# Kernel tuning notes

Measured on AMD Instinct MI355X. Metric: run time of the kernel, lower is better.

The kernel has to match this reference:

```python
"""Hybrid decoder layer (post-norm, DeepNorm residual scaling).

Each layer: one combined input projection of x feeds two causal token mixers and
their sigmoid gates. Mixer A is multi-head latent attention with low-rank
compressed KV and a decoupled rotary key. Mixer B is LongNet-style dilated
sliding-window attention with ALiBi; patterns (128,1),(512,4),(2048,16) are
merged per position using their softmax denominators. Each branch is projected
to D_MODEL, the branches are merged by per-channel sigmoid gates and passed
through one output projection. Then x <- LN(alpha*x + mixer(x)), followed by a
squared-ReLU MLP sublayer x <- LN(alpha*x + mlp(x)).

Inputs: x (BATCH, SEQ, D_MODEL) float32 plus per-layer parameters stacked on a
leading DEPTH axis. Output: (BATCH, SEQ, D_MODEL).
"""
import jax, jax.numpy as jnp
from jax import lax

D_MODEL = 1024
BATCH = 16
SEQ = 2048
DEPTH = 1

MLA_HEADS = 8
MLA_NOPE = 64
MLA_ROPE = 32
MLA_V = 64
Q_LORA = 384
KV_LORA = 256
ROPE_THETA = 10000.0
MLA_QK = MLA_NOPE + MLA_ROPE
MLA_WIDTH = MLA_HEADS * MLA_V

DIL_HEADS = 8
DIL_HEAD_DIM = 64
DIL_PATTERNS = ((128, 1), (512, 4), (2048, 16))
DIL_WIDTH = DIL_HEADS * DIL_HEAD_DIM

BLOCK = 128
N_BRANCH = 2
D_FF = 4 * D_MODEL
LN_EPS = 1e-5
RMS_EPS = 1e-6
NEG = -1e30
ALPHA = (2 * DEPTH) ** 0.25
BETA = (8 * DEPTH) ** -0.25

SPLITS = (Q_LORA,
          Q_LORA + KV_LORA,
          Q_LORA + KV_LORA + MLA_ROPE,
          Q_LORA + KV_LORA + MLA_ROPE + 3 * DIL_WIDTH)
IN_WIDTH = Q_LORA + KV_LORA + MLA_ROPE + 3 * DIL_WIDTH + N_BRANCH * D_MODEL


def layer_norm(x, g, b):
    xf = x.astype(jnp.float32)
    mu = jnp.mean(xf, axis=-1, keepdims=True)
    var = jnp.mean(jnp.square(xf - mu), axis=-1, keepdims=True)
    y = (xf - mu) * lax.rsqrt(var + LN_EPS) * g.astype(jnp.float32) + b.astype(jnp.float32)
    return y.astype(x.dtype)


def rms_norm(x, g):
    xf = x.astype(jnp.float32)
    y = xf * lax.rsqrt(jnp.mean(jnp.square(xf), axis=-1, keepdims=True) + RMS_EPS)
    return (y * g.astype(jnp.float32)).astype(x.dtype)


def apply_rope(t, pos):
    half = t.shape[-1] // 2
    inv = jnp.power(ROPE_THETA, -jnp.arange(half, dtype=jnp.float32) / half)
    ang = pos.astype(jnp.float32)[:, None] * inv[None, :]
    cos = jnp.cos(ang)[None, :, None, :]
    sin = jnp.sin(ang)[None, :, None, :]
    tf = t.astype(jnp.float32)
    t1, t2 = tf[..., :half], tf[..., half:]
    return jnp.concatenate([t1 * cos - t2 * sin, t1 * sin + t2 * cos], axis=-1).astype(t.dtype)


def alibi_slopes(n):
    return jnp.asarray([2.0 ** (-8.0 * (i + 1) / n) for i in range(n)], dtype=jnp.float32)


def mla_attention(q_a, kv_a, k_r, g_q_a, w_uq, g_kv_a, w_ukv):
    B, S, _ = q_a.shape
    pos = jnp.arange(S)
    q = (rms_norm(q_a, g_q_a) @ w_uq).reshape(B, S, MLA_HEADS, MLA_QK)
    q = jnp.concatenate([q[..., :MLA_NOPE], apply_rope(q[..., MLA_NOPE:], pos)], axis=-1)
    kv = (rms_norm(kv_a, g_kv_a) @ w_ukv).reshape(B, S, MLA_HEADS, MLA_NOPE + MLA_V)
    k_rope = apply_rope(k_r[:, :, None, :], pos)
    k = jnp.concatenate([kv[..., :MLA_NOPE],
                         jnp.broadcast_to(k_rope, (B, S, MLA_HEADS, MLA_ROPE))], axis=-1)
    v = kv[..., MLA_NOPE:]
    scale = MLA_QK ** -0.5
    nb = S // BLOCK
    q_blocks = q.reshape(B, nb, BLOCK, MLA_HEADS, MLA_QK).transpose(1, 0, 2, 3, 4)
    kpos = jnp.arange(S)

    def one_block(args):
        qb, i = args
        s = jnp.einsum('bqhd,bkhd->bhqk', qb, k).astype(jnp.float32) * scale
        qpos = i * BLOCK + jnp.arange(BLOCK)
        s = jnp.where((kpos[None, :] <= qpos[:, None])[None, None], s, NEG)
        p = jax.nn.softmax(s, axis=-1).astype(v.dtype)
        return jnp.einsum('bhqk,bkhd->bqhd', p, v)

    o = lax.map(one_block, (q_blocks, jnp.arange(nb)))
    return o.transpose(1, 0, 2, 3, 4).reshape(B, S, MLA_WIDTH)


def dilated_pattern(q, k, v, window, dilation, slopes):
    B, S, H, Dh = q.shape
    L = S // dilation
    J = window // dilation
    C = min(BLOCK, L)
    nb = -(-L // C)
    Lp = nb * C

    def to_classes(t):
        t = t.reshape(B, L, dilation, H, Dh).transpose(0, 2, 1, 3, 4)
        t = jnp.pad(t, ((0, 0), (0, 0), (0, Lp - L), (0, 0), (0, 0)))
        return t.reshape(B, dilation, nb, C, H, Dh)

    def with_prev(t):
        prev = jnp.pad(t, ((0, 0), (0, 0), (1, 0), (0, 0), (0, 0), (0, 0)))[:, :, :-1]
        return jnp.concatenate([prev, t], axis=3)

    def from_classes(t):
        X = t.shape[-1]
        t = t.reshape(B, dilation, Lp, H, X)[:, :, :L]
        return t.transpose(0, 2, 1, 3, 4).reshape(B, S, H, X)

    qc = to_classes(q)
    kc = with_prev(to_classes(k))
    vc = with_prev(to_classes(v))
    s = jnp.einsum('brnqhd,brnkhd->brnhqk', qc, kc).astype(jnp.float32) * (Dh ** -0.5)
    qi = jnp.arange(C)[:, None] + C
    ki = jnp.arange(2 * C)[None, :]
    dist = qi - ki
    valid = (dist >= 0) & (dist <= J)
    key_exists = (jnp.arange(nb)[:, None] > 0) | (jnp.arange(2 * C)[None, :] >= C)
    mask = valid[None] & key_exists[:, None, :]
    bias = -slopes[:, None, None] * (dilation * dist).astype(jnp.float32)[None]
    s = jnp.where(mask[None, None, :, None], s + bias, NEG)
    m = jnp.max(s, axis=-1)
    p = jnp.exp(s - m[..., None])
    den = jnp.sum(p, axis=-1)
    o = jnp.einsum('brnhqk,brnkhd->brnqhd', p, vc.astype(jnp.float32))
    den_t = den.transpose(0, 1, 2, 4, 3)[..., None]
    m_t = m.transpose(0, 1, 2, 4, 3)[..., None]
    return from_classes(o / den_t), from_classes(m_t), from_classes(den_t)


def dilated_attention(q, k, v):
    slopes = alibi_slopes(DIL_HEADS)
    res = [dilated_pattern(q, k, v, w, d, slopes) for (w, d) in DIL_PATTERNS]
    m_all = res[0][1]
    for r in res[1:]:
        m_all = jnp.maximum(m_all, r[1])
    num = 0.0
    tot = 0.0
    for o, m, den in res:
        wgt = den * jnp.exp(m - m_all)
        num = num + wgt * o
        tot = tot + wgt
    return (num / tot).astype(q.dtype)


def hybrid_layer(x, w_in, b_gate, g_q_a, w_uq, g_kv_a, w_ukv, w_o_mla, w_o_dil,
                 w_out, ln1_g, ln1_b, w_ff1, w_ff2, ln2_g, ln2_b):
    B, S, D = x.shape
    proj = x @ w_in
    q_a, kv_a, k_r, qkv_d, gates = jnp.split(proj, SPLITS, axis=-1)
    y_a = mla_attention(q_a, kv_a, k_r, g_q_a, w_uq, g_kv_a, w_ukv) @ w_o_mla
    qkv_d = qkv_d.reshape(B, S, 3, DIL_HEADS, DIL_HEAD_DIM)
    o_b = dilated_attention(qkv_d[:, :, 0], qkv_d[:, :, 1], qkv_d[:, :, 2])
    y_b = o_b.reshape(B, S, DIL_WIDTH) @ w_o_dil
    g = jax.nn.sigmoid(gates.reshape(B, S, N_BRANCH, D) + b_gate)
    mixed = (g[:, :, 0] * y_a + g[:, :, 1] * y_b) @ w_out
    h = layer_norm(ALPHA * x + mixed, ln1_g, ln1_b)
    f = jnp.square(jax.nn.relu(h @ w_ff1)) @ w_ff2
    return layer_norm(ALPHA * h + f, ln2_g, ln2_b)


def setup_inputs(seed: int = 0) -> dict:
    key = jax.random.key(seed)
    ks = jax.random.split(key, 20)
    f32 = jnp.float32

    def nrm(k, shape, fan_in, scale=1.0):
        return jax.random.normal(k, shape, f32) * (fan_in ** -0.5) * scale

    def gain(k, shape):
        return 1.0 + 0.02 * jax.random.normal(k, shape, f32)

    def small(k, shape):
        return 0.02 * jax.random.normal(k, shape, f32)

    L_ = DEPTH
    return {
        'x': jax.random.normal(ks[0], (BATCH, SEQ, D_MODEL), f32),
        'w_in': nrm(ks[1], (L_, D_MODEL, IN_WIDTH), D_MODEL),
        'b_gate': small(ks[2], (L_, N_BRANCH, D_MODEL)),
        'g_q_a': gain(ks[3], (L_, Q_LORA)),
        'w_uq': nrm(ks[4], (L_, Q_LORA, MLA_HEADS * MLA_QK), Q_LORA),
        'g_kv_a': gain(ks[5], (L_, KV_LORA)),
        'w_ukv': nrm(ks[6], (L_, KV_LORA, MLA_HEADS * (MLA_NOPE + MLA_V)), KV_LORA),
        'w_o_mla': nrm(ks[7], (L_, MLA_WIDTH, D_MODEL), MLA_WIDTH, BETA),
        'w_o_dil': nrm(ks[8], (L_, DIL_WIDTH, D_MODEL), DIL_WIDTH, BETA),
        'w_out': nrm(ks[9], (L_, D_MODEL, D_MODEL), D_MODEL, BETA),
        'ln1_g': gain(ks[10], (L_, D_MODEL)),
        'ln1_b': small(ks[11], (L_, D_MODEL)),
        'w_ff1': nrm(ks[12], (L_, D_MODEL, D_FF), D_MODEL, BETA),
        'w_ff2': nrm(ks[13], (L_, D_FF, D_MODEL), D_FF, BETA),
        'ln2_g': gain(ks[14], (L_, D_MODEL)),
        'ln2_b': small(ks[15], (L_, D_MODEL)),
    }


def reference(x, w_in, b_gate, g_q_a, w_uq, g_kv_a, w_ukv, w_o_mla, w_o_dil,
              w_out, ln1_g, ln1_b, w_ff1, w_ff2, ln2_g, ln2_b):
    for l in range(DEPTH):
        x = hybrid_layer(x, w_in[l], b_gate[l], g_q_a[l], w_uq[l], g_kv_a[l], w_ukv[l],
                         w_o_mla[l], w_o_dil[l], w_out[l], ln1_g[l], ln1_b[l],
                         w_ff1[l], w_ff2[l], ln2_g[l], ln2_b[l])
    return x
```

## Files before the change

### kernel.hip

```cpp
#include <hip/hip_runtime.h>
#include <hip/hip_cooperative_groups.h>
#include <cstdio>
#include <cstdint>
namespace cg = cooperative_groups;

#define LAS __attribute__((address_space(3)))
typedef unsigned short bf16_t;
typedef float f32x4 __attribute__((ext_vector_type(4)));
typedef unsigned u32x4 __attribute__((ext_vector_type(4)));
typedef unsigned u32x2 __attribute__((ext_vector_type(2)));

constexpr int BATCH = 16, SEQ = 2048, DM = 1024, M = BATCH * SEQ;
constexpr int NH = 8;
constexpr int QLORA = 384, KVLORA = 256, ROPE = 32, NOPE = 64, VD = 64, QK = 96;
constexpr int NIN = 4352;
constexpr int PSW = 768, QKVDW = 1536, GATEW = 2048;
constexpr int DFF = 4096;
constexpr float LN_EPS = 1e-5f, RMS_EPS = 1e-6f;
constexpr float ALPHA = 1.189207115002721f;
constexpr float LOG2E = 1.4426950408889634f;
constexpr float QSCALE = 0.10206207261596577f * LOG2E;

constexpr size_t MiB = 1u << 20;
constexpr size_t WS_WIN = 2 * MiB;
constexpr size_t WS_WUQ = 11 * MiB;
constexpr size_t WS_WUKV = 12 * MiB;
constexpr size_t WS_WOAB = 13 * MiB;
constexpr size_t WS_WOUT = 15 * MiB;
constexpr size_t WS_WFF1 = 17 * MiB;
constexpr size_t WS_WFF2 = 25 * MiB;
constexpr size_t WS_ROPE = 33 * MiB;
constexpr size_t WS_SUMSQ = 33 * MiB + 512 * 1024;
constexpr size_t WS_PS = 34 * MiB;
constexpr size_t WS_QKVD = 82 * MiB;
constexpr size_t WS_GATES = 178 * MiB;
constexpr size_t WS_XB = 306 * MiB;
constexpr size_t WS_KV = 370 * MiB;
constexpr size_t WS_OAB = 434 * MiB;
constexpr size_t WS_KR = 498 * MiB;
constexpr size_t WS_HID = 34 * MiB;
constexpr size_t WS_END = 500 * MiB;

__device__ __forceinline__ float bf2f(bf16_t v) { return __uint_as_float((unsigned)v << 16); }
__device__ __forceinline__ unsigned f2bf(float f) { unsigned u = __float_as_uint(f); return (u + 0x7fffu + ((u >> 16) & 1u)) >> 16; }
__device__ __forceinline__ unsigned pk2(float lo, float hi) { return f2bf(lo) | (f2bf(hi) << 16); }
__device__ __forceinline__ float lo16(unsigned u) { return __uint_as_float(u << 16); }
__device__ __forceinline__ float hi16(unsigned u) { return __uint_as_float(u & 0xffff0000u); }
__device__ __forceinline__ float wave_sum(float v) {
#pragma unroll
    for (int o = 1; o < 64; o <<= 1) v += __shfl_xor(v, o);
    return v;
}

struct Args { const float* in[16]; float* out; unsigned char* ws; int ph_lo, ph_hi; };

__device__ __forceinline__ int lane_id() { int t = threadIdx.x; asm volatile("" : "+v"(t)); return t & 63; }
__device__ __forceinline__ long gt_id() { return (long)blockIdx.x * 512 + threadIdx.x; }
struct Ctx {
    int wave, gw, ngw; long ngt;
    const float *x, *w_in, *b_gate, *g_q_a, *w_uq, *g_kv_a, *w_ukv, *w_o_mla, *w_o_dil, *w_out, *ln1_g, *ln1_b, *w_ff1, *w_ff2, *ln2_g, *ln2_b;
    float* out; unsigned char* ws;
    bf16_t *WIN, *WUQ, *WUKV, *WOAB, *WOUT, *WFF1, *WFF2, *PS, *QKVD, *GATES, *XB, *Q, *MIXIN, *KV, *T, *HB, *OAB, *KR, *HID;
    float* ROPET; float* SUMSQ;
};

__device__ __forceinline__ void transpose_item(const float* W, int Nsrc, int src_n0, const float* kscale, bf16_t* WT, int K, int dst_n0, int k0, LAS float* scr, int lane) {
#pragma unroll 8
    for (int i = 0; i < 32; ++i) {
        const int kk = 2 * i + (lane >> 5);
        float v = 0.f;
        if (src_n0 >= 0) { v = W[(size_t)(k0 + kk) * Nsrc + src_n0 + (lane & 31)]; if (kscale) v *= kscale[k0 + kk]; }
        scr[kk * 33 + (lane & 31)] = v;
    }
    asm volatile("s_waitcnt lgkmcnt(0)" ::: "memory");
    const int c = lane & 7;
#pragma unroll
    for (int j = 0; j < 4; ++j) {
        const int n = (lane >> 3) + 8 * j; const LAS float* s = scr + (8 * c) * 33 + n;
        u32x4 o; o.x = pk2(s[0 * 33], s[1 * 33]); o.y = pk2(s[2 * 33], s[3 * 33]); o.z = pk2(s[4 * 33], s[5 * 33]); o.w = pk2(s[6 * 33], s[7 * 33]);
        *(u32x4*)(WT + (size_t)(dst_n0 + n) * K + k0 + 8 * c) = o;
    }
    asm volatile("s_waitcnt lgkmcnt(0)" ::: "memory");
}
__device__ __forceinline__ bool tr_matrix(int& r, const float* W, int K, int Nsrc, int Ndst, bool in_map, const float* kscale, bf16_t* WT, int dst_row_off, LAS float* scr, int lane) {
    const int nblk = Ndst / 32, items = (K / 64) * nblk;
    if (r >= items) { r -= items; return false; }
    const int kb = r / nblk, nb = r % nblk, n0 = nb * 32;
    int src = n0;
    if (in_map) src = (n0 < 672) ? n0 : (n0 < 768 ? -1 : n0 - 96);
    transpose_item(W, Nsrc, src, kscale, WT, K, dst_row_off + n0, kb * 64, scr, lane);
    return true;
}
__device__ __forceinline__ void p0_prologue(Ctx& C, LAS unsigned char* lds) {
    LAS float* scr = (LAS float*)(lds + C.wave * 16384);
    constexpr int NITEMS = 16 * 136 + 6 * 24 + 4 * 32 + 8 * 32 + 8 * 32 + 16 * 32 + 16 * 128 + 64 * 32;
    for (int it = C.gw; it < NITEMS; it += C.ngw) {
        int r = it;
        if (tr_matrix(r, C.w_in, 1024, 4256, NIN, true, nullptr, C.WIN, 0, scr, lane_id())) continue;
        if (tr_matrix(r, C.w_uq, QLORA, 768, 768, false, C.g_q_a, C.WUQ, 0, scr, lane_id())) continue;
        if (tr_matrix(r, C.w_ukv, KVLORA, 1024, 1024, false, C.g_kv_a, C.WUKV, 0, scr, lane_id())) continue;
        if (tr_matrix(r, C.w_o_mla, 512, 1024, 1024, false, nullptr, C.WOAB, 0, scr, lane_id())) continue;
        if (tr_matrix(r, C.w_o_dil, 512, 1024, 1024, false, nullptr, C.WOAB, 1024, scr, lane_id())) continue;
        if (tr_matrix(r, C.w_out, 1024, 1024, 1024, false, nullptr, C.WOUT, 0, scr, lane_id())) continue;
        if (tr_matrix(r, C.w_ff1, 1024, 4096, 4096, false, nullptr, C.WFF1, 0, scr, lane_id())) continue;
        tr_matrix(r, C.w_ff2, 4096, 1024, 1024, false, nullptr, C.WFF2, 0, scr, lane_id());
    }
    {
        const f32x4* xs = (const f32x4*)C.x; u32x2* xd = (u32x2*)C.XB; const long n4 = (long)M * DM / 4;
        for (long i = gt_id(); i < n4; i += C.ngt) { const f32x4 v = xs[i]; u32x2 o; o.x = pk2(v.x, v.y); o.y = pk2(v.z, v.w); xd[i] = o; }
    }
    for (long i = gt_id(); i < SEQ * 16; i += C.ngt) {
        const int pos = (int)(i >> 4), j = (int)(i & 15);
        const float inv = powf(10000.0f, -(float)j / 16.0f); const float ang = (float)pos * inv;
        C.ROPET[2 * i] = cosf(ang); C.ROPET[2 * i + 1] = sinf(ang);
    }
    for (long i = gt_id(); i < (long)M * 2; i += C.ngt) C.SUMSQ[i] = 0.f;
}

template <class F> __device__ __forceinline__ void naive_gemm(Ctx& C, const bf16_t* A, int lda, const bf16_t* Bt, int ldb, int Mr, int N, int K, F epi) {
    const int n4 = N / 4; const long total = (long)Mr * n4;
    for (long idx = gt_id(); idx < total; idx += C.ngt) {
        const int m = (int)(idx / n4), n0 = (int)(idx % n4) * 4;
        float a0 = 0.f, a1 = 0.f, a2 = 0.f, a3 = 0.f, ss = 0.f;
        const bf16_t* ar = A + (size_t)m * lda; const bf16_t* br = Bt + (size_t)n0 * ldb;
        for (int k = 0; k < K; k += 8) {
            const u32x4 av = *(const u32x4*)(ar + k);
            const u32x4 b0 = *(const u32x4*)(br + k), b1 = *(const u32x4*)(br + ldb + k), b2 = *(const u32x4*)(br + 2 * ldb + k), b3 = *(const u32x4*)(br + 3 * ldb + k);
#pragma unroll
            for (int e = 0; e < 4; ++e) {
                const float al = lo16(av[e]), ah = hi16(av[e]);
                ss += al * al + ah * ah;
                a0 += al * lo16(b0[e]) + ah * hi16(b0[e]); a1 += al * lo16(b1[e]) + ah * hi16(b1[e]);
                a2 += al * lo16(b2[e]) + ah * hi16(b2[e]); a3 += al * lo16(b3[e]) + ah * hi16(b3[e]);
            }
        }
        epi(m, n0, a0, a1, a2, a3, ss);
    }
}
__device__ __forceinline__ float sigmoidf_(float v) { return 1.0f / (1.0f + __expf(-v)); }

__device__ __forceinline__ void p1_naive(Ctx& C) {
    naive_gemm(C, C.XB, DM, C.WIN, DM, M, NIN, DM, [&](int m, int n0, float a0, float a1, float a2, float a3, float) {
        u32x2 o;
        if (n0 < PSW) { o.x = pk2(a0, a1); o.y = pk2(a2, a3); *(u32x2*)(C.PS + (size_t)m * PSW + n0) = o; }
        else if (n0 < PSW + QKVDW) { o.x = pk2(a0, a1); o.y = pk2(a2, a3); *(u32x2*)(C.QKVD + (size_t)m * QKVDW + (n0 - PSW)) = o; }
        else { const int g = n0 - PSW - QKVDW; const f32x4 b = *(const f32x4*)(C.b_gate + g);
            o.x = pk2(sigmoidf_(a0 + b.x), sigmoidf_(a1 + b.y)); o.y = pk2(sigmoidf_(a2 + b.z), sigmoidf_(a3 + b.w)); *(u32x2*)(C.GATES + (size_t)m * GATEW + g) = o; }
    });
}
__device__ __forceinline__ void p2_naive(Ctx& C) {
    naive_gemm(C, C.PS, PSW, C.WUQ, QLORA, M, 768, QLORA, [&](int m, int n0, float a0, float a1, float a2, float a3, float ss) {
        const float rs = rsqrtf(ss * (1.0f / QLORA) + RMS_EPS) * QSCALE;
        u32x2 o; o.x = pk2(a0 * rs, a1 * rs); o.y = pk2(a2 * rs, a3 * rs); *(u32x2*)(C.Q + (size_t)m * 768 + n0) = o;
    });
    naive_gemm(C, C.PS + QLORA, PSW, C.WUKV, KVLORA, M, 1024, KVLORA, [&](int m, int n0, float a0, float a1, float a2, float a3, float ss) {
        const float rs = rsqrtf(ss * (1.0f / KVLORA) + RMS_EPS);
        u32x2 o; o.x = pk2(a0 * rs, a1 * rs); o.y = pk2(a2 * rs, a3 * rs); *(u32x2*)(C.KV + (size_t)m * 1024 + n0) = o;
    });
    for (long idx = gt_id(); idx < (long)M * 16; idx += C.ngt) {
        const int m = (int)(idx >> 4), j = (int)(idx & 15), pos = m % SEQ;
        const float c = C.ROPET[2 * (pos * 16 + j)], s = C.ROPET[2 * (pos * 16 + j) + 1];
        const float t1 = bf2f(C.PS[(size_t)m * PSW + 640 + j]), t2 = bf2f(C.PS[(size_t)m * PSW + 656 + j]);
        C.KR[(size_t)m * 32 + j] = (bf16_t)f2bf(t1 * c - t2 * s); C.KR[(size_t)m * 32 + 16 + j] = (bf16_t)f2bf(t1 * s + t2 * c);
    }
}
__device__ __forceinline__ void p2b_naive_qrope(Ctx& C) {
    for (long idx = gt_id(); idx < (long)M * NH * 16; idx += C.ngt) {
        const int j = (int)(idx & 15), h = (int)((idx >> 4) & 7), m = (int)(idx >> 7), pos = m % SEQ;
        const float c = C.ROPET[2 * (pos * 16 + j)], s = C.ROPET[2 * (pos * 16 + j) + 1];
        bf16_t* p = C.Q + (size_t)m * 768 + h * 96 + 64 + j;
        const float t1 = bf2f(p[0]), t2 = bf2f(p[16]);
        p[0] = (bf16_t)f2bf(t1 * c - t2 * s); p[16] = (bf16_t)f2bf(t1 * s + t2 * c);
    }
}

__device__ __forceinline__ void p3_naive_mla(Ctx& C) {
    for (long idx = gt_id(); idx < (long)BATCH * NH * SEQ; idx += C.ngt) {
        const int q = (int)(idx % SEQ), h = (int)((idx / SEQ) % NH), b = (int)(idx / (SEQ * NH));
        const size_t m = (size_t)b * SEQ + q;
        u32x4 qv[12];
#pragma unroll
        for (int i = 0; i < 12; ++i) qv[i] = *(const u32x4*)(C.Q + m * 768 + h * 96 + i * 8);
        float o[64];
#pragma unroll
        for (int d = 0; d < 64; ++d) o[d] = 0.f;
        float mx = -1e30f, l = 0.f;
        const int kmax = __builtin_amdgcn_readfirstlane(q | 63);
        for (int k = 0; k <= kmax; ++k) {
            const size_t mk = (size_t)b * SEQ + k;
            const bf16_t* kp = C.KV + mk * 1024 + h * 128; const bf16_t* rp = C.KR + mk * 32;
            float s = 0.f;
#pragma unroll
            for (int i = 0; i < 8; ++i) { const u32x4 kv = *(const u32x4*)(kp + i * 8);
#pragma unroll
                for (int e = 0; e < 4; ++e) s += lo16(qv[i][e]) * lo16(kv[e]) + hi16(qv[i][e]) * hi16(kv[e]); }
#pragma unroll
            for (int i = 0; i < 4; ++i) { const u32x4 kv = *(const u32x4*)(rp + i * 8);
#pragma unroll
                for (int e = 0; e < 4; ++e) s += lo16(qv[8 + i][e]) * lo16(kv[e]) + hi16(qv[8 + i][e]) * hi16(kv[e]); }
            if (k <= q) {
                const float mn = fmaxf(mx, s), f = exp2f(mx - mn), p = exp2f(s - mn);
                l = l * f + p; mx = mn;
#pragma unroll
                for (int i = 0; i < 8; ++i) { const u32x4 vv = *(const u32x4*)(kp + 64 + i * 8);
#pragma unroll
                    for (int e = 0; e < 4; ++e) { o[i * 8 + 2 * e] = o[i * 8 + 2 * e] * f + p * lo16(vv[e]); o[i * 8 + 2 * e + 1] = o[i * 8 + 2 * e + 1] * f + p * hi16(vv[e]); } }
            }
        }
        const float il = 1.0f / l;
        bf16_t* op = C.OAB + m * 512 + h * 64;
#pragma unroll
        for (int i = 0; i < 8; ++i) { u32x4 w; w.x = pk2(o[i * 8] * il, o[i * 8 + 1] * il); w.y = pk2(o[i * 8 + 2] * il, o[i * 8 + 3] * il); w.z = pk2(o[i * 8 + 4] * il, o[i * 8 + 5] * il); w.w = pk2(o[i * 8 + 6] * il, o[i * 8 + 7] * il); *(u32x4*)(op + i * 8) = w; }
    }
}
__device__ __forceinline__ void p3_naive_dil(Ctx& C) {
    for (long idx = gt_id(); idx < (long)BATCH * NH * SEQ; idx += C.ngt) {
        const int t = (int)(idx % SEQ), h = (int)((idx / SEQ) % NH), b = (int)(idx / (SEQ * NH));
        const size_t m = (size_t)b * SEQ + t;
        const float slope = exp2f(-(float)(h + 1));
        u32x4 qv[8];
#pragma unroll
        for (int i = 0; i < 8; ++i) qv[i] = *(const u32x4*)(C.QKVD + m * QKVDW + h * 64 + i * 8);
        float num[64];
#pragma unroll
        for (int d = 0; d < 64; ++d) num[d] = 0.f;
        float m_all = -1e30f, tot = 0.f;
        for (int p = 0; p < 3; ++p) {
            const int dil = (p == 0) ? 1 : (p == 1 ? 4 : 16);
            float o[64];
#pragma unroll
            for (int d = 0; d < 64; ++d) o[d] = 0.f;
            float mx = -1e30f, l = 0.f;
            for (int j = 0; j <= 128; ++j) {
                const int tk = t - j * dil; if (tk < 0) break;
                const bf16_t* kp = C.QKVD + ((size_t)b * SEQ + tk) * QKVDW + 512 + h * 64;
                float s = 0.f;
#pragma unroll
                for (int i = 0; i < 8; ++i) { const u32x4 kv = *(const u32x4*)(kp + i * 8);
#pragma unroll
                    for (int e = 0; e < 4; ++e) s += lo16(qv[i][e]) * lo16(kv[e]) + hi16(qv[i][e]) * hi16(kv[e]); }
                s = s * 0.125f - slope * (float)(dil * j);
                const float mn = fmaxf(mx, s), f = __expf(mx - mn), pe = __expf(s - mn);
                l = l * f + pe; mx = mn;
#pragma unroll
                for (int i = 0; i < 8; ++i) { const u32x4 vv = *(const u32x4*)(kp + 512 + i * 8);
#pragma unroll
                    for (int e = 0; e < 4; ++e) { o[i * 8 + 2 * e] = o[i * 8 + 2 * e] * f + pe * lo16(vv[e]); o[i * 8 + 2 * e + 1] = o[i * 8 + 2 * e + 1] * f + pe * hi16(vv[e]); } }
            }
            const float mn = fmaxf(m_all, mx), fa = __expf(m_all - mn), fb = __expf(mx - mn);
            tot = tot * fa + l * fb; m_all = mn;
#pragma unroll
            for (int d = 0; d < 64; ++d) num[d] = num[d] * fa + o[d] * fb;
        }
        const float it = 1.0f / tot;
        bf16_t* op = C.OAB + ((size_t)M + m) * 512 + h * 64;
#pragma unroll
        for (int i = 0; i < 8; ++i) { u32x4 w; w.x = pk2(num[i * 8] * it, num[i * 8 + 1] * it); w.y = pk2(num[i * 8 + 2] * it, num[i * 8 + 3] * it); w.z = pk2(num[i * 8 + 4] * it, num[i * 8 + 5] * it); w.w = pk2(num[i * 8 + 6] * it, num[i * 8 + 7] * it); *(u32x4*)(op + i * 8) = w; }
    }
}
__device__ __forceinline__ void p4_naive(Ctx& C) {
    naive_gemm(C, C.OAB, 512, C.WOAB, 512, M, 1024, 512, [&](int m, int n0, float a0, float a1, float a2, float a3, float) {
        const u32x2 g = *(const u32x2*)(C.GATES + (size_t)m * GATEW + n0);
// ... 297 lines not shown
#pragma unroll
                for (int bj = 0; bj < 2; ++bj)
#pragma unroll
                    for (int n = 0; n < 2; ++n) *(f32x4*)(out + off + bj * HALF + n * 16) = bs[mm][bj][n] * ALPHA + acc[ai][bj][m][n]; }
            asm volatile("" ::: "memory");
          }
    }
};
struct EpiSqRelu {
    static constexpr bool PERM = true;
    bf16_t* H;
    __device__ __forceinline__ void operator()(const AccT& acc, const Unit& u, int wr, int wc, int fr, int fq) const {
        const int row0 = u.pm * BM + wr * 64 + fr, col0 = u.pn * BM + wc * 32 + 8 * fq;
#pragma unroll
        for (int ai = 0; ai < 2; ++ai)
#pragma unroll
            for (int m = 0; m < 4; ++m) { bf16_t* rowp = H + (size_t)(row0 + ai * HALF + m * 16) * DFF + col0;
#pragma unroll
                for (int bj = 0; bj < 2; ++bj) { f32x4 v0 = acc[ai][bj][m][0], v1 = acc[ai][bj][m][1];
#pragma unroll
                    for (int e = 0; e < 4; ++e) { const float a = fmaxf(v0[e], 0.f), b = fmaxf(v1[e], 0.f); v0[e] = a * a; v1[e] = b * b; }
                    *(u32x4*)(rowp + bj * HALF) = pack8(v0, v1); } }
    }
};
}

namespace fa {
typedef short bf16x8 __attribute__((ext_vector_type(8)));
typedef short s16x4 __attribute__((ext_vector_type(4)));
typedef short v4i16_t __attribute__((ext_vector_type(4)));
typedef float f32x16 __attribute__((ext_vector_type(16)));
constexpr int VBUF = 4096;
__device__ __forceinline__ s16x4 vtr(LAS const unsigned char* p) { return __builtin_bit_cast(s16x4, __builtin_amdgcn_ds_read_tr16_b64_v4i16((LAS v4i16_t*)p)); }
__device__ __forceinline__ unsigned cvtpk(float lo, float hi) { unsigned r; asm volatile("v_cvt_pk_bf16_f32 %0, %1, %2" : "=v"(r) : "v"(lo), "v"(hi)); return r; }
struct State { f32x16 o0, o1; float m, l; };
__device__ __forceinline__ void st_init(State& st) { st.o0 = f32x16{}; st.o1 = f32x16{}; st.m = -1e30f; st.l = 0.f; }
__device__ __forceinline__ void v_store(LAS unsigned char* vb, const u32x4 (&vr)[4], int lane) {
#pragma unroll
    for (int i = 0; i < 4; ++i) { const int key = (i * 64 + lane) >> 3, c = lane & 7; *(LAS u32x4*)(vb + (c >> 2) * 2048 + key * 64 + (c & 3) * 16) = vr[i]; }
}
__device__ __forceinline__ void softmax_pv(State& st, f32x16& t, LAS const unsigned char* vb, int lane) {
    float mx = fmaxf(fmaxf(t[0], t[1]), fmaxf(t[2], t[3]));
#pragma unroll
    for (int r = 4; r < 16; r += 4) mx = fmaxf(mx, fmaxf(fmaxf(t[r], t[r + 1]), fmaxf(t[r + 2], t[r + 3])));
    mx = fmaxf(mx, __shfl_xor(mx, 32));
    const float mn = fmaxf(st.m, mx);
    if (__any(mn > st.m)) { const float sc = __builtin_amdgcn_exp2f(st.m - mn); st.l *= sc; st.o0 *= sc; st.o1 *= sc; st.m = mn; }
    float sum = 0.f;
#pragma unroll
    for (int r = 0; r < 16; ++r) { t[r] = __builtin_amdgcn_exp2f(t[r] - mn); sum += t[r]; }
    st.l += sum;
    u32x4 w0, w1;
    w0.x = cvtpk(t[0], t[1]); w0.y = cvtpk(t[2], t[3]); w0.z = cvtpk(t[4], t[5]); w0.w = cvtpk(t[6], t[7]);
    w1.x = cvtpk(t[8], t[9]); w1.y = cvtpk(t[10], t[11]); w1.z = cvtpk(t[12], t[13]); w1.w = cvtpk(t[14], t[15]);
    const bf16x8 pf0 = __builtin_bit_cast(bf16x8, w0), pf1 = __builtin_bit_cast(bf16x8, w1);
    LAS const unsigned char* vp = vb + (4 * (lane >> 5) + ((lane & 15) >> 2)) * 64 + (16 * ((lane >> 4) & 1) + 4 * (lane & 3)) * 2;
#define FA_VF(d0, s) ([&]() { const s16x4 a = vtr(vp + (d0) * 2048 + (s) * 1024), b = vtr(vp + (d0) * 2048 + (s) * 1024 + 512); return (bf16x8){a[0], a[1], a[2], a[3], b[0], b[1], b[2], b[3]}; }())
    const bf16x8 v00 = FA_VF(0, 0), v01 = FA_VF(0, 1), v10 = FA_VF(1, 0), v11 = FA_VF(1, 1);
#undef FA_VF
    st.o0 = __builtin_amdgcn_mfma_f32_32x32x16_bf16(v00, pf0, st.o0, 0, 0, 0);
    st.o1 = __builtin_amdgcn_mfma_f32_32x32x16_bf16(v10, pf0, st.o1, 0, 0, 0);
    st.o0 = __builtin_amdgcn_mfma_f32_32x32x16_bf16(v01, pf1, st.o0, 0, 0, 0);
    st.o1 = __builtin_amdgcn_mfma_f32_32x32x16_bf16(v11, pf1, st.o1, 0, 0, 0);
}
__device__ __forceinline__ void o_store(State& st, bf16_t* orow, int lane) {
    const float lt = st.l + __shfl_xor(st.l, 32); const float il = 1.0f / lt; const int hi = lane >> 5;
#pragma unroll
    for (int rr = 0; rr < 4; ++rr) {
        u32x2 a, b; a.x = cvtpk(st.o0[4 * rr] * il, st.o0[4 * rr + 1] * il); a.y = cvtpk(st.o0[4 * rr + 2] * il, st.o0[4 * rr + 3] * il);
        b.x = cvtpk(st.o1[4 * rr] * il, st.o1[4 * rr + 1] * il); b.y = cvtpk(st.o1[4 * rr + 2] * il, st.o1[4 * rr + 3] * il);
        *(u32x2*)(orow + 8 * rr + 4 * hi) = a; *(u32x2*)(orow + 32 + 8 * rr + 4 * hi) = b;
    }
}
__device__ __forceinline__ void mla_item(const bf16_t* Q, const bf16_t* KV, const bf16_t* KR, bf16_t* O, int b, int h, int qt, LAS unsigned char* vl, int lane) {
    const int r32 = lane & 31, hi = lane >> 5;
    const size_t mq = (size_t)b * SEQ + 32 * qt + r32;
    bf16x8 qf[6];
#pragma unroll
    for (int ds = 0; ds < 6; ++ds) qf[ds] = *(const bf16x8*)(Q + mq * 768 + h * 96 + 16 * ds + 8 * hi);
    State st; st_init(st);
    bf16x8 kn[6]; u32x4 vr[4];
#define MLA_LOAD(kt) do { const size_t mk_ = (size_t)b * SEQ + 32 * (kt) + r32; \
        _Pragma("unroll") for (int ds = 0; ds < 4; ++ds) kn[ds] = *(const bf16x8*)(KV + mk_ * 1024 + h * 128 + 16 * ds + 8 * hi); \
        _Pragma("unroll") for (int e = 0; e < 2; ++e) kn[4 + e] = *(const bf16x8*)(KR + mk_ * 32 + 16 * e + 8 * hi); \
        _Pragma("unroll") for (int i = 0; i < 4; ++i) vr[i] = *(const u32x4*)(KV + ((size_t)b * SEQ + 32 * (kt) + ((i * 64 + lane) >> 3)) * 1024 + h * 128 + 64 + (lane & 7) * 8); } while (0)
    MLA_LOAD(0);
    v_store(vl, vr, lane);
    for (int kt = 0; kt <= qt; ++kt) {
        bf16x8 kf[6];
#pragma unroll
        for (int ds = 0; ds < 6; ++ds) kf[ds] = kn[ds];
        if (kt < qt) MLA_LOAD(kt + 1);
        f32x16 s = f32x16{};
#pragma unroll
        for (int ds = 0; ds < 6; ++ds) s = __builtin_amdgcn_mfma_f32_32x32x16_bf16(kf[ds], qf[ds], s, 0, 0, 0);
        if (kt == qt) {
#pragma unroll
            for (int r = 0; r < 16; ++r) { const int key = (r & 3) + 8 * (r >> 2) + 4 * hi; if (key > r32) s[r] = -INFINITY; }
        }
        asm volatile("" ::: "memory");
        softmax_pv(st, s, vl + (kt & 1) * VBUF, lane);
        asm volatile("" ::: "memory");
        if (kt < qt) v_store(vl + ((kt + 1) & 1) * VBUF, vr, lane);
    }
#undef MLA_LOAD
    o_store(st, O + mq * 512 + h * 64, lane);
}
__device__ __forceinline__ void dil_item(const bf16_t* QKVD, bf16_t* O, int b, int h, int r, int pb, LAS unsigned char* vl, int lane) {
    const int r32 = lane & 31, hi = lane >> 5;
    const size_t mq = (size_t)b * SEQ + 4 * (32 * pb + r32) + r;
    bf16x8 qf[4];
#pragma unroll
    for (int ds = 0; ds < 4; ++ds) qf[ds] = *(const bf16x8*)(QKVD + mq * QKVDW + h * 64 + 16 * ds + 8 * hi);
    const float slope2 = __builtin_amdgcn_exp2f(-(float)(h + 1)) * LOG2E;
    constexpr float C1 = 0.125f * LOG2E;
    State st; st_init(st);
    const int nt = (pb + 1) + (pb >= 1 ? 6 : 3);
    bf16x8 kn[4]; u32x4 vr[4];
#define DIL_TILE(t, rho, kb) do { if ((t) <= pb) { rho = r; kb = (t); } else { const int u_ = (t) - (pb + 1); if (pb >= 1) { rho = (r + 1 + (u_ >> 1)) & 3; kb = pb - 1 + (u_ & 1); } else { rho = (r + 1 + u_) & 3; kb = 0; } } } while (0)
#define DIL_LOAD(rho, kb) do { const size_t mk_ = (size_t)b * SEQ + 4 * (32 * (kb) + r32) + (rho); \
        _Pragma("unroll") for (int ds = 0; ds < 4; ++ds) kn[ds] = *(const bf16x8*)(QKVD + mk_ * QKVDW + 512 + h * 64 + 16 * ds + 8 * hi); \
        _Pragma("unroll") for (int i = 0; i < 4; ++i) vr[i] = *(const u32x4*)(QKVD + ((size_t)b * SEQ + 4 * (32 * (kb) + ((i * 64 + lane) >> 3)) + (rho)) * QKVDW + 1024 + h * 64 + (lane & 7) * 8); } while (0)
    int rho, kb; DIL_TILE(0, rho, kb);
    DIL_LOAD(rho, kb);
    v_store(vl, vr, lane);
    for (int t = 0; t < nt; ++t) {
        bf16x8 kf[4];
#pragma unroll
        for (int ds = 0; ds < 4; ++ds) kf[ds] = kn[ds];
        const int dbase = 128 * (pb - kb) + (r - rho);
        int rho2 = 0, kb2 = 0;
        if (t + 1 < nt) { DIL_TILE(t + 1, rho2, kb2); DIL_LOAD(rho2, kb2); }
        f32x16 s = f32x16{};
#pragma unroll
        for (int ds = 0; ds < 4; ++ds) s = __builtin_amdgcn_mfma_f32_32x32x16_bf16(kf[ds], qf[ds], s, 0, 0, 0);
        const int dl = dbase + 4 * r32 - 16 * hi;
#pragma unroll
        for (int rg = 0; rg < 16; ++rg) {
            const int d = dl - 4 * ((rg & 3) + 8 * (rg >> 2));
            const int w = (d <= 128 ? 1 : 0) + (((d & 3) == 0 && d <= 512) ? 1 : 0) + ((d & 15) == 0 ? 1 : 0);
            const float lw = (d < 0 || w == 0) ? -INFINITY : (w == 1 ? 0.f : (w == 2 ? 1.f : 1.5849625007f));
            s[rg] = s[rg] * C1 - slope2 * (float)d + lw;
        }
        asm volatile("" ::: "memory");
        softmax_pv(st, s, vl + (t & 1) * VBUF, lane);
        asm volatile("" ::: "memory");
        if (t + 1 < nt) v_store(vl + ((t + 1) & 1) * VBUF, vr, lane);
        rho = rho2; kb = kb2;
    }
#undef DIL_TILE
#undef DIL_LOAD
    o_store(st, O + ((size_t)M + mq) * 512 + h * 64, lane);
}
}
__device__ __forceinline__ void p3_fast_mla_only(Ctx& C, LAS unsigned char* lds) {
    LAS unsigned char* vl = lds + C.wave * (2 * fa::VBUF);
    for (int pid = C.gw; pid < BATCH * NH * 32; pid += C.ngw) {
        const int bh = pid >> 5, sidx = pid & 31;
        fa::mla_item(C.Q, C.KV, C.KR, C.OAB, bh >> 3, bh & 7, 63 - sidx, vl, lane_id());
        fa::mla_item(C.Q, C.KV, C.KR, C.OAB, bh >> 3, bh & 7, sidx, vl, lane_id());
    }
}
__device__ __forceinline__ void p3_fast_dil_only(Ctx& C, LAS unsigned char* lds) {
    LAS unsigned char* vl = lds + C.wave * (2 * fa::VBUF);
    for (int pid = C.gw; pid < BATCH * NH * 32; pid += C.ngw) {
        const int bh = pid >> 5, r = (pid >> 3) & 3, sidx = pid & 7;
        fa::dil_item(C.QKVD, C.OAB, bh >> 3, bh & 7, r, 15 - sidx, vl, lane_id());
        fa::dil_item(C.QKVD, C.OAB, bh >> 3, bh & 7, r, sidx, vl, lane_id());
    }
}
__device__ __forceinline__ void p3_fast(Ctx& C, LAS unsigned char* lds) {
    LAS unsigned char* vl = lds + C.wave * (2 * fa::VBUF);
    for (int pid = C.gw; pid < BATCH * NH * 32; pid += C.ngw) {
        const int bh = pid >> 5, sidx = pid & 31;
        fa::mla_item(C.Q, C.KV, C.KR, C.OAB, bh >> 3, bh & 7, 63 - sidx, vl, lane_id());
        fa::mla_item(C.Q, C.KV, C.KR, C.OAB, bh >> 3, bh & 7, sidx, vl, lane_id());
    }
    for (int pid = C.gw; pid < BATCH * NH * 32; pid += C.ngw) {
        const int bh = pid >> 5, r = (pid >> 3) & 3, sidx = pid & 7;
        fa::dil_item(C.QKVD, C.OAB, bh >> 3, bh & 7, r, 15 - sidx, vl, lane_id());
        fa::dil_item(C.QKVD, C.OAB, bh >> 3, bh & 7, r, sidx, vl, lane_id());
    }
}

#ifndef F_IN
#define F_IN 1
#endif
#ifndef F_UP
#define F_UP 1
#endif
#ifndef F_MIX
#define F_MIX 1
#endif
#ifndef F_OUT
#define F_OUT 1
#endif
#ifndef F_FF1
#define F_FF1 1
#endif
#ifndef F_FF2
#define F_FF2 1
#endif
#ifndef F_ATTN
#define F_ATTN 1
#endif
#ifndef F_PROBE
#define F_PROBE 0
#endif
__device__ __forceinline__ void kr_rope(Ctx& C) {
    for (long idx = gt_id(); idx < (long)M * 16; idx += C.ngt) {
        const int m = (int)(idx >> 4), j = (int)(idx & 15), pos = m % SEQ;
        const float c = C.ROPET[2 * (pos * 16 + j)], s = C.ROPET[2 * (pos * 16 + j) + 1];
        const float t1 = bf2f(C.PS[(size_t)m * PSW + 640 + j]), t2 = bf2f(C.PS[(size_t)m * PSW + 656 + j]);
        C.KR[(size_t)m * 32 + j] = (bf16_t)f2bf(t1 * c - t2 * s); C.KR[(size_t)m * 32 + 16 + j] = (bf16_t)f2bf(t1 * s + t2 * c);
    }
}

#define XB_TMO      128
#define XB_XCNT(j)  (256  + 64 * (j))
#define XB_XSUB(j)  (1280 + 64 * (j))
#define XB_XGEN(j)  (2304 + 64 * (j))
#define XB_TOP      3328
#define XB_TOPGEN   3392
#define XCD_BAR_WORDS 3456
#define XB_SPIN_CAP (1u << 22)
__device__ __forceinline__ unsigned xb_ld(unsigned* p)              { return __hip_atomic_load(p, __ATOMIC_RELAXED, __HIP_MEMORY_SCOPE_AGENT); }
__device__ __forceinline__ unsigned xb_add(unsigned* p, unsigned v) { return __hip_atomic_fetch_add(p, v, __ATOMIC_RELAXED, __HIP_MEMORY_SCOPE_AGENT); }
__device__ __forceinline__ unsigned xb_xcc_id() { return (unsigned)__builtin_amdgcn_s_getreg((3 << 11) | 20) & 0xFu; }
#define XB_SPIN(cond, bar) do { unsigned _sp = 0; while (cond) { __builtin_amdgcn_s_sleep(1); \
    if ((++_sp & 255u) == 0u) { if (xb_ld(&(bar)[XB_TMO])) break; if (_sp > XB_SPIN_CAP) { atomicAdd(&(bar)[XB_TMO], 1u); break; } } } } while (0)
struct XcdBarrier { unsigned* bar; unsigned x; volatile LAS unsigned* st; };
__device__ __forceinline__ XcdBarrier xcd_barrier_post(unsigned* bar, volatile LAS unsigned* st) {
    XcdBarrier b; b.bar = bar; b.x = xb_xcc_id(); b.st = st;
    if (threadIdx.x == 0) (void)xb_add(&bar[XB_XCNT(b.x)], 1u);
    return b;
}
__device__ __forceinline__ void xcd_barrier_complete(unsigned* bar, unsigned x, unsigned& nloc, unsigned& nx) {
    const unsigned G = gridDim.x * gridDim.y * gridDim.z;
    unsigned sum, cnt, mine, sp = 0u;
    for (;;) {
        sum = 0u; cnt = 0u; mine = 0u;
#pragma unroll
        for (unsigned j = 0; j < 16; ++j) { const unsigned c = xb_ld(&bar[XB_XCNT(j)]); sum += c; cnt += (c > 0u) ? 1u : 0u; mine = (j == x) ? c : mine; }
        if (sum == G) break;
        __builtin_amdgcn_s_sleep(1);
        if ((++sp & 255u) == 0u) { if (xb_ld(&bar[XB_TMO])) break; if (sp > XB_SPIN_CAP) { atomicAdd(&bar[XB_TMO], 1u); break; } }
    }
    nloc = mine > 0u ? mine : 1u; nx = cnt > 0u ? cnt : 1u;
}
__device__ __forceinline__ void xcd_barrier(const XcdBarrier& b) {
    asm volatile("s_waitcnt vmcnt(0)" ::: "memory");
    __syncthreads();
    if (threadIdx.x == 0) {
        unsigned* bar = b.bar;
        __builtin_amdgcn_s_waitcnt(0);
        unsigned nloc = b.st[0], nx = b.st[1];
        if (nloc == 0u) { xcd_barrier_complete(bar, b.x, nloc, nx); b.st[0] = nloc; b.st[1] = nx; }
        const unsigned old = xb_add(&bar[XB_XSUB(b.x)], 1u);
        const unsigned gen = old / nloc;
        if (old + 1u == (gen + 1u) * nloc) {
            __builtin_amdgcn_fence(__ATOMIC_RELEASE, "agent");
            asm volatile("s_waitcnt vmcnt(0)" ::: "memory");
            const unsigned og = xb_add(&bar[XB_TOP], 1u);
            const unsigned tg = og / nx;
            if (og + 1u == (tg + 1u) * nx) xb_add(&bar[XB_TOPGEN], 1u);
            else XB_SPIN(xb_ld(&bar[XB_TOPGEN]) == tg, bar);
            __builtin_amdgcn_fence(__ATOMIC_ACQUIRE, "agent");
            xb_add(&bar[XB_XGEN(b.x)], 1u);
            asm volatile("s_waitcnt vmcnt(0)" ::: "memory");
        } else {
            XB_SPIN(xb_ld(&bar[XB_XGEN(b.x)]) == gen, bar);
            __builtin_amdgcn_fence(__ATOMIC_ACQUIRE, "agent");
            asm volatile("s_waitcnt vmcnt(0)" ::: "memory");
        }
    }
    __syncthreads();
}

constexpr int NTHREADS = 512;
constexpr int LDS_BYTES = 147456;
constexpr int NPHASES = 12;

__global__ void __launch_bounds__(NTHREADS, 2) fwd_megakernel(Args args) {
    extern __shared__ __attribute__((aligned(16))) unsigned char lds_raw[];
    LAS unsigned char* lds = (LAS unsigned char*)lds_raw;
    cg::grid_group grid = cg::this_grid();
    Ctx C;
    C.wave = __builtin_amdgcn_readfirstlane((int)threadIdx.x >> 6);
    C.gw = blockIdx.x * (NTHREADS / 64) + C.wave; C.ngw = gridDim.x * (NTHREADS / 64);
    C.ngt = (long)gridDim.x * NTHREADS;
    C.x = args.in[0]; C.w_in = args.in[1]; C.b_gate = args.in[2]; C.g_q_a = args.in[3]; C.w_uq = args.in[4]; C.g_kv_a = args.in[5]; C.w_ukv = args.in[6];
    C.w_o_mla = args.in[7]; C.w_o_dil = args.in[8]; C.w_out = args.in[9]; C.ln1_g = args.in[10]; C.ln1_b = args.in[11]; C.w_ff1 = args.in[12]; C.w_ff2 = args.in[13];
    C.ln2_g = args.in[14]; C.ln2_b = args.in[15]; C.out = args.out; C.ws = args.ws;
    unsigned char* ws = args.ws;
    C.WIN = (bf16_t*)(ws + WS_WIN); C.WUQ = (bf16_t*)(ws + WS_WUQ); C.WUKV = (bf16_t*)(ws + WS_WUKV); C.WOAB = (bf16_t*)(ws + WS_WOAB); C.WOUT = (bf16_t*)(ws + WS_WOUT);
    C.WFF1 = (bf16_t*)(ws + WS_WFF1); C.WFF2 = (bf16_t*)(ws + WS_WFF2); C.ROPET = (float*)(ws + WS_ROPE); C.SUMSQ = (float*)(ws + WS_SUMSQ);
    C.PS = (bf16_t*)(ws + WS_PS); C.QKVD = (bf16_t*)(ws + WS_QKVD); C.GATES = (bf16_t*)(ws + WS_GATES); C.XB = (bf16_t*)(ws + WS_XB); C.Q = C.XB; C.MIXIN = C.XB;
    C.KV = (bf16_t*)(ws + WS_KV); C.T = C.KV; C.HB = C.KV; C.OAB = (bf16_t*)(ws + WS_OAB); C.KR = (bf16_t*)(ws + WS_KR); C.HID = (bf16_t*)(ws + WS_HID);

    const int G = gridDim.x, cu = blockIdx.x;
    volatile LAS unsigned* misc = (volatile LAS unsigned*)(lds + 131072 + 320);
    if (threadIdx.x < 16) misc[threadIdx.x] = 0u;
    __syncthreads();
    XcdBarrier xbar = xcd_barrier_post((unsigned*)(args.ws) + 1024, misc + 8);
#if F_PROBE == 5
#define SYNC() do { xcd_barrier(xbar); xcd_barrier(xbar); } while (0)
#else
#define SYNC() xcd_barrier(xbar)
#endif
    p0_prologue(C, lds);
#if F_PROBE == 6
    p0_prologue(C, lds);
#endif
    grid.sync();
#if F_IN
    { pg8::Gemm g{C.XB, C.WIN, DM, DM, DM}; pg8::StaticOrder S; S.init(M, NIN, G, cu);
      pg8::EpiIn E{C.PS, C.QKVD, C.GATES, C.b_gate, C.SUMSQ, true};
      pg8::gemm_phase<pg8::EpiIn, pg8::StaticOrder, true>(lds, g, S, E);
#if F_PROBE == 4
      pg8::EpiIn E2{C.PS, C.QKVD, C.GATES, C.b_gate, C.SUMSQ, false};
      pg8::gemm_phase<pg8::EpiIn, pg8::StaticOrder, true>(lds, g, S, E2);
#endif
    }
    SYNC();
#else
    p1_naive(C); SYNC();
#endif
#if F_UP
#ifndef T_NOQ
    { pg8::Gemm g{C.PS, C.WUQ, QLORA, PSW, QLORA}; pg8::StaticOrder S; S.init(M, 768, G, cu);
      pg8::EpiQ E{C.Q, C.SUMSQ, C.ROPET};
      pg8::gemm_phase<pg8::EpiQ, pg8::StaticOrder, true>(lds, g, S, E); }
#endif
#ifndef T_NOKV
    { pg8::Gemm g{C.PS + QLORA, C.WUKV, KVLORA, PSW, KVLORA}; pg8::StaticOrder S; S.init(M, 1024, G, cu);
      pg8::EpiKV E{C.KV, C.SUMSQ};
      pg8::gemm_phase<pg8::EpiKV, pg8::StaticOrder, true>(lds, g, S, E); }
#endif
    kr_rope(C);
#if F_PROBE == 7
    { pg8::Gemm g{C.PS, C.WUQ, QLORA, PSW, QLORA}; pg8::StaticOrder S; S.init(M, 768, G, cu);
      pg8::EpiQ E{C.Q, C.SUMSQ, C.ROPET};
      pg8::gemm_phase<pg8::EpiQ, pg8::StaticOrder, true>(lds, g, S, E); }
    { pg8::Gemm g{C.PS + QLORA, C.WUKV, KVLORA, PSW, KVLORA}; pg8::StaticOrder S; S.init(M, 1024, G, cu);
      pg8::EpiKV E{C.KV, C.SUMSQ};
      pg8::gemm_phase<pg8::EpiKV, pg8::StaticOrder, true>(lds, g, S, E); }
    kr_rope(C);
#endif
    SYNC();
#else
    p2_naive(C); SYNC();
    p2b_naive_qrope(C); SYNC();
#endif
#if F_ATTN == 1
    p3_fast(C, lds);
#if F_PROBE == 1
    p3_fast_mla_only(C, lds);
#elif F_PROBE == 2
    p3_fast_dil_only(C, lds);
#endif
#elif F_ATTN == 2
    p3_naive_mla(C); p3_fast_dil_only(C, lds);
#elif F_ATTN == 3
    p3_fast_mla_only(C, lds); p3_naive_dil(C);
#else
    p3_naive_mla(C); p3_naive_dil(C);
#endif
    SYNC();
#if F_MIX
    { pg8::Gemm g{C.OAB, C.WOAB, 512, 512, 512}; pg8::PairOrder S; S.init(M, 1024, G, cu);
      pg8::EpiMix E{C.GATES, C.T, C.MIXIN};
      pg8::gemm_phase<pg8::EpiMix, pg8::PairOrder, true>(lds, g, S, E);
#if F_PROBE == 8
      pg8::gemm_phase<pg8::EpiMix, pg8::PairOrder, true>(lds, g, S, E);
#endif
    }
    SYNC();
#else
    p4_naive(C); SYNC();
    p4b_naive(C); SYNC();
#endif
#if F_OUT
    { pg8::Gemm g{C.MIXIN, C.WOUT, DM, DM, DM}; pg8::StaticOrder S; S.init(M, DM, G, cu);
      pg8::EpiRes E{C.x, C.out};
      pg8::gemm_phase<pg8::EpiRes, pg8::StaticOrder, true>(lds, g, S, E);
#if F_PROBE == 9
      pg8::gemm_phase<pg8::EpiRes, pg8::StaticOrder, true>(lds, g, S, E);
#endif
    }
    SYNC();
#else
    p5_naive(C); SYNC();
#endif
#if F_PROBE == 10
    ln_rows(C, C.ln1_g, C.ln1_b, C.PS, (float*)(C.ws + 100 * MiB));
#endif
    ln_rows(C, C.ln1_g, C.ln1_b, C.HB); SYNC();
#if F_FF1
    { pg8::Gemm g{C.HB, C.WFF1, DM, DM, DM}; pg8::StaticOrder S; S.init(M, DFF, G, cu);
      pg8::EpiSqRelu E{C.HID};
      pg8::gemm_phase<pg8::EpiSqRelu, pg8::StaticOrder, true>(lds, g, S, E);
#if F_PROBE == 3
      pg8::gemm_phase<pg8::EpiSqRelu, pg8::StaticOrder, true>(lds, g, S, E);
#endif
    }
    SYNC();
#else
    p7_naive(C); SYNC();
#endif
#if F_FF2
    { pg8::Gemm g{C.HID, C.WFF2, DFF, DFF, DFF}; pg8::StaticOrder S; S.init(M, DM, G, cu);
      pg8::EpiRes E{C.out, C.out};
      pg8::gemm_phase<pg8::EpiRes, pg8::StaticOrder, true>(lds, g, S, E); }
    SYNC();
#else
    p8_naive(C); SYNC();
#endif
#if F_PROBE == 10
    ln_rows(C, C.ln2_g, C.ln2_b, nullptr, (float*)(C.ws + 300 * MiB));
#endif
    ln_rows(C, C.ln2_g, C.ln2_b, nullptr);
#undef SYNC
}

extern "C" void kernel_launch(void* const* d_in, const int* in_sizes, int n_in, void* d_out, int out_size, void* d_ws, size_t ws_size, hipStream_t stream) {
    static int grid = 0;
    if (grid == 0) {
        if (n_in != 16 || in_sizes[0] != M * DM || out_size != M * DM || ws_size < WS_END) {
            fprintf(stderr, "kernel_launch: unexpected shapes: n_in %d in0 %d out %d ws %zu (need >= %zu)\n", n_in, n_in > 0 ? in_sizes[0] : -1, out_size, ws_size, (size_t)WS_END);
            grid = -1; return;
        }
        int dev = 0, cus = 0, per_cu = 0;
        (void)hipGetDevice(&dev);
        (void)hipDeviceGetAttribute(&cus, hipDeviceAttributeMultiprocessorCount, dev);
        (void)hipFuncSetAttribute((const void*)fwd_megakernel, hipFuncAttributeMaxDynamicSharedMemorySize, LDS_BYTES);
        (void)hipOccupancyMaxActiveBlocksPerMultiprocessor(&per_cu, (const void*)fwd_megakernel, NTHREADS, LDS_BYTES);
        if (per_cu < 1) { fprintf(stderr, "kernel_launch: occupancy query returned %d\n", per_cu); per_cu = 1; }
        (void)hipGetLastError();
        grid = cus * per_cu;
    }
    if (grid < 0) return;
    if (hipMemsetAsync(d_ws, 0, 65536, stream) != hipSuccess) { fprintf(stderr, "kernel_launch: memset of the barrier words failed\n"); return; }
    Args a{};
    for (int i = 0; i < 16; ++i) a.in[i] = (const float*)d_in[i];
    a.out = (float*)d_out; a.ws = (unsigned char*)d_ws; a.ph_lo = 0; a.ph_hi = NPHASES;
    void* kargs[] = {&a};
    hipError_t e = hipLaunchCooperativeKernel((const void*)fwd_megakernel, dim3(grid), dim3(NTHREADS), kargs, LDS_BYTES, stream);
    if (e != hipSuccess) fprintf(stderr, "cooperative launch failed: %s (grid %d)\n", hipGetErrorString(e), grid);
}
```

Baseline: 1.689 ms.

## Restructure MLA attention into block-cooperative units with triple-buffered async LDS loads

Replaces the per-wave MLA attention item with a workgroup-level unit. All waves of a block cooperatively stream 64-key K/V tiles into a three-stage LDS ring using global_load_lds, synchronised with waitcnt and barriers, and each wave handles 32 query rows of a 256-row query block. This shares K/V loads across waves and overlaps global fetches with MFMA compute, at the cost of block-wide barriers and causal load imbalance inside a block. The x-to-bf16 conversion loop is also unrolled by four to put more loads in flight, and a probe-only duplicate FF2 GEMM is added behind a flag.

```diff
diff --git a/kernel.hip b/kernel.hip
--- a/kernel.hip
+++ b/kernel.hip
@@ -107,7 +107,13 @@
     }
     {
         const f32x4* xs = (const f32x4*)C.x; u32x2* xd = (u32x2*)C.XB; const long n4 = (long)M * DM / 4;
-        for (long i = gt_id(); i < n4; i += C.ngt) { const f32x4 v = xs[i]; u32x2 o; o.x = pk2(v.x, v.y); o.y = pk2(v.z, v.w); xd[i] = o; }
+        for (long i = gt_id(); i < n4; i += 4 * C.ngt) {
+            f32x4 v[4];
+#pragma unroll
+            for (int j = 0; j < 4; ++j) if (i + j * C.ngt < n4) v[j] = xs[i + j * C.ngt];
+#pragma unroll
+            for (int j = 0; j < 4; ++j) if (i + j * C.ngt < n4) { u32x2 o; o.x = pk2(v[j].x, v[j].y); o.y = pk2(v[j].z, v[j].w); xd[i + j * C.ngt] = o; }
+        }
     }
     for (long i = gt_id(); i < SEQ * 16; i += C.ngt) {
         const int pos = (int)(i >> 4), j = (int)(i & 15);
@@ -711,6 +717,71 @@
 #undef DIL_LOAD
     o_store(st, O + ((size_t)M + mq) * 512 + h * 64, lane);
 }
+constexpr int KST = 64 * 96 * 2, VST = 64 * 64 * 2, STAGE = KST + VST, NST = 3;
+__device__ __forceinline__ void glds16(const void* src, LAS unsigned char* dst) { __builtin_amdgcn_global_load_lds((const unsigned*)src, (LAS unsigned*)dst, 16, 0, 0); }
+__device__ __forceinline__ void mla_issue(const bf16_t* KV, const bf16_t* KR, int b, int h, int kt, LAS unsigned char* st, int w, int lane) {
+    const int key = lane & 31, hh = lane >> 5; const size_t row0 = (size_t)b * SEQ + 64 * kt;
+    { const int sk = w >> 2, ds = w & 3; glds16(KV + (row0 + 32 * sk + key) * 1024 + h * 128 + 16 * ds + 8 * hh, st + (sk * 6 + ds) * 1024); }
+    { const int sk = (w & 3) >> 1, e = w & 1; glds16(KR + (row0 + 32 * sk + key) * 32 + 16 * e + 8 * hh, st + (sk * 6 + 4 + e) * 1024); }
+    { const int sk = w >> 2, i = w & 3, d0 = i >> 1, kv = ((i & 1) * 64 + lane) >> 2, cc = lane & 3;
+      glds16(KV + (row0 + 32 * sk + kv) * 1024 + h * 128 + 64 + (d0 * 4 + cc) * 8, st + KST + sk * 4096 + i * 1024); }
+}
+__device__ __forceinline__ void softmax_pv2(State& st, f32x16& t0, f32x16& t1, LAS const unsigned char* vb, int lane) {
+    float mx = fmaxf(fmaxf(t0[0], t0[1]), fmaxf(t1[0], t1[1]));
+#pragma unroll
+    for (int r = 2; r < 16; r += 2) mx = fmaxf(mx, fmaxf(fmaxf(t0[r], t0[r + 1]), fmaxf(t1[r], t1[r + 1])));
+    mx = fmaxf(mx, __shfl_xor(mx, 32));
+    const float mn = fmaxf(st.m, mx);
+    if (__any(mn > st.m)) { const float sc = __builtin_amdgcn_exp2f(st.m - mn); st.l *= sc; st.o0 *= sc; st.o1 *= sc; st.m = mn; }
+    float sum = 0.f;
+#pragma unroll
+    for (int r = 0; r < 16; ++r) { t0[r] = __builtin_amdgcn_exp2f(t0[r] - mn); t1[r] = __builtin_amdgcn_exp2f(t1[r] - mn); sum += t0[r] + t1[r]; }
+    st.l += sum;
+    LAS const unsigned char* vp = vb + (4 * (lane >> 5) + ((lane & 15) >> 2)) * 64 + (16 * ((lane >> 4) & 1) + 4 * (lane & 3)) * 2;
+#define FA_VF(sk, d0, s) ([&]() { const s16x4 a = vtr(vp + (sk) * 4096 + (d0) * 2048 + (s) * 1024), b = vtr(vp + (sk) * 4096 + (d0) * 2048 + (s) * 1024 + 512); return (bf16x8){a[0], a[1], a[2], a[3], b[0], b[1], b[2], b[3]}; }())
+#define FA_PF(t, s) ([&]() { u32x4 w; w.x = cvtpk(t[8 * (s)], t[8 * (s) + 1]); w.y = cvtpk(t[8 * (s) + 2], t[8 * (s) + 3]); w.z = cvtpk(t[8 * (s) + 4], t[8 * (s) + 5]); w.w = cvtpk(t[8 * (s) + 6], t[8 * (s) + 7]); return __builtin_bit_cast(bf16x8, w); }())
+    { const bf16x8 p = FA_PF(t0, 0); st.o0 = __builtin_amdgcn_mfma_f32_32x32x16_bf16(FA_VF(0, 0, 0), p, st.o0, 0, 0, 0); st.o1 = __builtin_amdgcn_mfma_f32_32x32x16_bf16(FA_VF(0, 1, 0), p, st.o1, 0, 0, 0); }
+    { const bf16x8 p = FA_PF(t0, 1); st.o0 = __builtin_amdgcn_mfma_f32_32x32x16_bf16(FA_VF(0, 0, 1), p, st.o0, 0, 0, 0); st.o1 = __builtin_amdgcn_mfma_f32_32x32x16_bf16(FA_VF(0, 1, 1), p, st.o1, 0, 0, 0); }
+    { const bf16x8 p = FA_PF(t1, 0); st.o0 = __builtin_amdgcn_mfma_f32_32x32x16_bf16(FA_VF(1, 0, 0), p, st.o0, 0, 0, 0); st.o1 = __builtin_amdgcn_mfma_f32_32x32x16_bf16(FA_VF(1, 1, 0), p, st.o1, 0, 0, 0); }
+    { const bf16x8 p = FA_PF(t1, 1); st.o0 = __builtin_amdgcn_mfma_f32_32x32x16_bf16(FA_VF(1, 0, 1), p, st.o0, 0, 0, 0); st.o1 = __builtin_amdgcn_mfma_f32_32x32x16_bf16(FA_VF(1, 1, 1), p, st.o1, 0, 0, 0); }
+#undef FA_VF
+#undef FA_PF
+}
+__device__ __forceinline__ void mla_unit(const bf16_t* Q, const bf16_t* KV, const bf16_t* KR, bf16_t* O, int b, int h, int qb, LAS unsigned char* ring, int w, int lane) {
+    const int r32 = lane & 31, hi = lane >> 5;
+    const size_t mq = (size_t)b * SEQ + 256 * qb + 32 * w + r32;
+    const int NT = 4 * qb + 4, tmax = 4 * qb + (w >> 1);
+    mla_issue(KV, KR, b, h, 0, ring, w, lane);
+    mla_issue(KV, KR, b, h, 1, ring + STAGE, w, lane);
+    bf16x8 qf[6];
+#pragma unroll
+    for (int ds = 0; ds < 6; ++ds) qf[ds] = *(const bf16x8*)(Q + mq * 768 + h * 96 + 16 * ds + 8 * hi);
+    State st; st_init(st);
+    int sc = 0, sn2 = 2;
+    for (int t = 0; t < NT; ++t) {
+        if (t + 1 < NT) asm volatile("s_waitcnt vmcnt(3)" ::: "memory"); else asm volatile("s_waitcnt vmcnt(0)" ::: "memory");
+        __builtin_amdgcn_s_barrier(); asm volatile("" ::: "memory");
+        if (t + 2 < NT) mla_issue(KV, KR, b, h, t + 2, ring + sn2 * STAGE, w, lane);
+        if (t <= tmax) {
+            LAS const unsigned char* kb = ring + sc * STAGE;
+            f32x16 s0 = f32x16{}, s1 = f32x16{};
+#pragma unroll
+            for (int ds = 0; ds < 6; ++ds) {
+                const bf16x8 k0 = *(LAS const bf16x8*)(kb + (ds * 64 + lane) * 16), k1 = *(LAS const bf16x8*)(kb + ((6 + ds) * 64 + lane) * 16);
+                s0 = __builtin_amdgcn_mfma_f32_32x32x16_bf16(k0, qf[ds], s0, 0, 0, 0); s1 = __builtin_amdgcn_mfma_f32_32x32x16_bf16(k1, qf[ds], s1, 0, 0, 0);
+            }
+            if (t == tmax) {
+                const int qoff = 32 * (w & 1) + r32;
+#pragma unroll
+                for (int r = 0; r < 16; ++r) { const int key = (r & 3) + 8 * (r >> 2) + 4 * hi; if (key > qoff) s0[r] = -INFINITY; if (32 + key > qoff) s1[r] = -INFINITY; }
+            }
+            softmax_pv2(st, s0, s1, kb + KST, lane);
+        }
+        sc = (sc == NST - 1) ? 0 : sc + 1; sn2 = (sn2 == NST - 1) ? 0 : sn2 + 1;
+    }
+    o_store(st, O + mq * 512 + h * 64, lane);
+    asm volatile("s_waitcnt lgkmcnt(0)" ::: "memory"); __builtin_amdgcn_s_barrier(); asm volatile("" ::: "memory");
+}
 }
 __device__ __forceinline__ void p3_fast_mla_only(Ctx& C, LAS unsigned char* lds) {
     LAS unsigned char* vl = lds + C.wave * (2 * fa::VBUF);
@@ -730,10 +801,10 @@
 }
 __device__ __forceinline__ void p3_fast(Ctx& C, LAS unsigned char* lds) {
     LAS unsigned char* vl = lds + C.wave * (2 * fa::VBUF);
-    for (int pid = C.gw; pid < BATCH * NH * 32; pid += C.ngw) {
-        const int bh = pid >> 5, sidx = pid & 31;
-        fa::mla_item(C.Q, C.KV, C.KR, C.OAB, bh >> 3, bh & 7, 63 - sidx, vl, lane_id());
-        fa::mla_item(C.Q, C.KV, C.KR, C.OAB, bh >> 3, bh & 7, sidx, vl, lane_id());
+    for (int pid = blockIdx.x; pid < BATCH * NH * 4; pid += gridDim.x) {
+        const int bh = pid >> 2, sidx = pid & 3;
+        fa::mla_unit(C.Q, C.KV, C.KR, C.OAB, bh >> 3, bh & 7, 7 - sidx, lds, C.wave, lane_id());
+        fa::mla_unit(C.Q, C.KV, C.KR, C.OAB, bh >> 3, bh & 7, sidx, lds, C.wave, lane_id());
     }
     for (int pid = C.gw; pid < BATCH * NH * 32; pid += C.ngw) {
         const int bh = pid >> 5, r = (pid >> 3) & 3, sidx = pid & 7;
@@ -970,6 +1041,10 @@
 #if F_FF2
     { pg8::Gemm g{C.HID, C.WFF2, DFF, DFF, DFF}; pg8::StaticOrder S; S.init(M, DM, G, cu);
       pg8::EpiRes E{C.out, C.out};
+#if F_PROBE == 11
+      pg8::EpiRes E2{C.out, (float*)(C.ws + 306 * MiB)};
+      pg8::gemm_phase<pg8::EpiRes, pg8::StaticOrder, true>(lds, g, S, E2);
+#endif
       pg8::gemm_phase<pg8::EpiRes, pg8::StaticOrder, true>(lds, g, S, E); }
     SYNC();
 #else
```

New measurement: 1.603 ms. -5.1%, faster.
